# Optimization experiments

Measured on AMD Instinct MI355X. Metric: run time of the kernel, lower is better.

The kernel has to match this reference:

```python
"""Hybrid bidirectional encoder trunk (DEPTH layers) applied with the same weights to two request groups.

Each layer:
  h = RMSNorm_pre(x)
  one combined input projection of h -> columns for
     mixer A: global GQA with per-head RMS-normalised q/k and 2-D axial rotary over the token grid
     mixer B: windowed GQA (|t-s| <= 128) with a learned per-head sink logit, 1-D rotary
     mixer C: Hawk/Griffin recurrent branch: centred width-4 depthwise conv -> bidirectional RG-LRU,
              multiplied by a GeLU gate branch
     per-channel merge gates (one D_MODEL-wide sigmoid gate per branch)
  each branch -> its own D_MODEL-wide projection, gated sum, one output projection
  x = x + RMSNorm_post(mixer_out)
  x = x + RMSNorm_post2(SquaredReLU-MLP(RMSNorm_pre2(x)))

Inputs : x_prompt (BATCH, SEQ, D_MODEL), x_sample (DEC_BATCH, DEC_SEQ, D_MODEL), per-layer weights stacked on a
         leading DEPTH axis.
Outputs: (y_prompt (BATCH, SEQ, D_MODEL), y_sample (DEC_BATCH, DEC_SEQ, D_MODEL)).
"""
import jax, jax.numpy as jnp
from jax import lax

D_MODEL = 2048
BATCH = 4
SEQ = 8192
DEPTH = 4
DEC_BATCH = 2
DEC_SEQ = 8192

HEAD_DIM = 128
A_HEADS = 8
A_KV = 2
B_HEADS = 8
B_KV = 2
C_WIDTH = 1024
C_BLOCKS = 8
C_BLOCK_W = C_WIDTH // C_BLOCKS
CONV_W = 4
LRU_C = 8.0
MIX_W = 1024
N_BRANCH = 3
FF = 4 * D_MODEL
WINDOW = 128
Q_BLOCK = 128
GRID_W = 64
ROPE_THETA = 10000.0
EPS = 1e-6

SPLIT_SIZES = (A_HEADS * HEAD_DIM, A_KV * HEAD_DIM, A_KV * HEAD_DIM,
               B_HEADS * HEAD_DIM, B_KV * HEAD_DIM, B_KV * HEAD_DIM,
               C_WIDTH, C_WIDTH, N_BRANCH * D_MODEL)
IN_W = 1024 + 256 + 256 + 1024 + 256 + 256 + 1024 + 1024 + 3 * 2048


def _rms_norm(x, g):
    xf = x.astype(jnp.float32)
    y = xf * lax.rsqrt(jnp.mean(jnp.square(xf), axis=-1, keepdims=True) + EPS)
    return (y * g.astype(jnp.float32)).astype(x.dtype)


def _rope_angles_1d(s):
    t = jnp.arange(s, dtype=jnp.float32)
    inv = ROPE_THETA ** (-jnp.arange(0, HEAD_DIM, 2, dtype=jnp.float32) / HEAD_DIM)
    return t[:, None] * inv[None, :]


def _rope_angles_axial(s):
    rows = s // GRID_W
    row = jnp.repeat(jnp.arange(rows, dtype=jnp.float32), GRID_W)
    col = jnp.tile(jnp.arange(GRID_W, dtype=jnp.float32), rows)
    half = HEAD_DIM // 2
    inv = ROPE_THETA ** (-jnp.arange(0, half, 2, dtype=jnp.float32) / half)
    return jnp.concatenate([row[:, None] * inv[None, :], col[:, None] * inv[None, :]], axis=-1)


def _apply_rope(x, ang):
    cos = jnp.cos(ang)[None, :, None, :]
    sin = jnp.sin(ang)[None, :, None, :]
    x1, x2 = jnp.split(x.astype(jnp.float32), 2, axis=-1)
    return jnp.concatenate([x1 * cos - x2 * sin, x2 * cos + x1 * sin], axis=-1).astype(x.dtype)


def _global_attention(q, k, v):
    b, s, h, d = q.shape
    kvh = k.shape[2]
    g = h // kvh
    nb = s // Q_BLOCK
    scale = d ** -0.5
    qb = q.reshape(b, nb, Q_BLOCK, kvh, g, d).transpose(1, 0, 2, 3, 4, 5)

    def block(qi):
        sc = jnp.einsum('bqhgd,bkhd->bhgqk', qi, k, preferred_element_type=jnp.float32) * scale
        p = jax.nn.softmax(sc, axis=-1)
        return jnp.einsum('bhgqk,bkhd->bqhgd', p.astype(v.dtype), v)

    o = lax.map(block, qb)
    return o.transpose(1, 0, 2, 3, 4, 5).reshape(b, s, h * d)


def _window_attention(q, k, v, sink):
    b, s, h, d = q.shape
    kvh = k.shape[2]
    g = h // kvh
    nb = s // Q_BLOCK
    scale = d ** -0.5
    pad = ((0, 0), (Q_BLOCK, Q_BLOCK), (0, 0), (0, 0))
    kp = jnp.pad(k, pad)
    vp = jnp.pad(v, pad)

    def bands(t):
        return jnp.concatenate(
            [t[:, o * Q_BLOCK: o * Q_BLOCK + s].reshape(b, nb, Q_BLOCK, kvh, d) for o in range(3)], axis=2)

    kb = bands(kp)
    vb = bands(vp)
    qb = q.reshape(b, nb, Q_BLOCK, kvh, g, d)
    sc = jnp.einsum('bnqhgd,bnkhd->bnhgqk', qb, kb, preferred_element_type=jnp.float32) * scale
    blk = jnp.arange(nb)[:, None, None] * Q_BLOCK
    qpos = blk + jnp.arange(Q_BLOCK)[None, :, None]
    kpos = blk - Q_BLOCK + jnp.arange(3 * Q_BLOCK)[None, None, :]
    valid = (jnp.abs(qpos - kpos) <= WINDOW) & (kpos >= 0) & (kpos < s)
    sc = jnp.where(valid[None, :, None, None], sc, -jnp.inf)
    sk = sink.astype(jnp.float32).reshape(kvh, g)[None, None, :, :, None, None]
    m = jnp.maximum(jnp.max(sc, axis=-1, keepdims=True), sk)
    e = jnp.exp(sc - m)
    p = e / (jnp.sum(e, axis=-1, keepdims=True) + jnp.exp(sk - m))
    o = jnp.einsum('bnhgqk,bnkhd->bnqhgd', p.astype(v.dtype), vb)
    return o.reshape(b, s, h * d)


def _lru_combine(c1, c2):
    a1, b1 = c1
    a2, b2 = c2
    return a1 * a2, a2 * b1 + b2


def _rglru_branch(xc, yc, conv_w, conv_b, gate_r_w, gate_r_b, gate_i_w, gate_i_b, lru_lambda):
    b, s, c = xc.shape
    left = CONV_W // 2
    xp = jnp.pad(xc, ((0, 0), (left, CONV_W - 1 - left), (0, 0)))
    u = conv_b
    for j in range(CONV_W):
        u = u + xp[:, j:j + s] * conv_w[j]
    ub = u.reshape(b, s, C_BLOCKS, C_BLOCK_W)
    uf = u.astype(jnp.float32)

    def direction(dd, reverse):
        r = jax.nn.sigmoid((jnp.einsum('bsnc,nce->bsne', ub, gate_r_w[dd]).reshape(b, s, c)
                            + gate_r_b[dd]).astype(jnp.float32))
        i = jax.nn.sigmoid((jnp.einsum('bsnc,nce->bsne', ub, gate_i_w[dd]).reshape(b, s, c)
                            + gate_i_b[dd]).astype(jnp.float32))
        log_a = LRU_C * r * jax.nn.log_sigmoid(lru_lambda[dd].astype(jnp.float32))
        a = jnp.exp(log_a)
        drive = jnp.sqrt(-jnp.expm1(2.0 * log_a)) * (i * uf)
        _, hs = lax.associative_scan(_lru_combine, (a, drive), axis=1, reverse=reverse)
        return hs

    hsum = direction(0, False) + direction(1, True)
    return (hsum * jax.nn.gelu(yc.astype(jnp.float32), approximate=True)).astype(xc.dtype)


def _mixer(h, p):
    b, s, _ = h.shape
    proj = h @ p['w_in']
    parts = []
    off = 0
    for sz in SPLIT_SIZES:
        parts.append(proj[..., off:off + sz])
        off += sz
    qa, ka, va, qb, kb, vb, xc, yc, gates = parts

    ang_ax = _rope_angles_axial(s)
    qa = _apply_rope(_rms_norm(qa.reshape(b, s, A_HEADS, HEAD_DIM), p['q_norm_a']), ang_ax)
    ka = _apply_rope(_rms_norm(ka.reshape(b, s, A_KV, HEAD_DIM), p['k_norm_a']), ang_ax)
    oa = _global_attention(qa, ka, va.reshape(b, s, A_KV, HEAD_DIM))

    ang_1d = _rope_angles_1d(s)
    qb = _apply_rope(qb.reshape(b, s, B_HEADS, HEAD_DIM), ang_1d)
    kb = _apply_rope(kb.reshape(b, s, B_KV, HEAD_DIM), ang_1d)
    ob = _window_attention(qb, kb, vb.reshape(b, s, B_KV, HEAD_DIM), p['sink_b'])

    oc = _rglru_branch(xc, yc, p['conv_w'], p['conv_b'], p['gate_r_w'], p['gate_r_b'],
                       p['gate_i_w'], p['gate_i_b'], p['lru_lambda'])

    g = jax.nn.sigmoid(gates.astype(jnp.float32)).astype(h.dtype).reshape(b, s, N_BRANCH, D_MODEL)
    wb = p['w_branch']
    merged = (g[:, :, 0] * (oa @ wb[0]) + g[:, :, 1] * (ob @ wb[1]) + g[:, :, 2] * (oc @ wb[2]))
    return merged @ p['w_out']


def _mlp(h, w_in, w_out):
    return jnp.square(jax.nn.relu(h @ w_in)) @ w_out


def _trunk(x, layers):
    for p in layers:
        x = x + _rms_norm(_mixer(_rms_norm(x, p['norm_mix_pre']), p), p['norm_mix_post'])
        x = x + _rms_norm(_mlp(_rms_norm(x, p['norm_ffn_pre']), p['w_ffn_in'], p['w_ffn_out']),
                          p['norm_ffn_post'])
    return x


def setup_inputs(seed: int = 0) -> dict:
    key = jax.random.key(seed)
    ks = jax.random.split(key, 24)
    f32 = jnp.float32
    nrm = lambda k, shape, scale: jax.random.normal(k, shape, f32) * scale
    gain = lambda k, shape: 1.0 + 0.05 * jax.random.normal(k, shape, f32)
    a_c = jax.random.uniform(ks[14], (DEPTH, 2, C_WIDTH), f32, 0.9, 0.999)
    a0 = a_c ** (1.0 / LRU_C)
    lru_lambda = jnp.log(a0) - jnp.log1p(-a0)
    return {
        'x_prompt': jax.random.normal(ks[0], (BATCH, SEQ, D_MODEL), f32),
        'x_sample': jax.random.normal(ks[1], (DEC_BATCH, DEC_SEQ, D_MODEL), f32),
        'norm_mix_pre': gain(ks[2], (DEPTH, D_MODEL)),
        'norm_mix_post': gain(ks[3], (DEPTH, D_MODEL)),
        'norm_ffn_pre': gain(ks[4], (DEPTH, D_MODEL)),
        'norm_ffn_post': gain(ks[5], (DEPTH, D_MODEL)),
        'w_in': nrm(ks[6], (DEPTH, D_MODEL, IN_W), D_MODEL ** -0.5),
        'q_norm_a': gain(ks[7], (DEPTH, HEAD_DIM)),
        'k_norm_a': gain(ks[8], (DEPTH, HEAD_DIM)),
        'sink_b': nrm(ks[9], (DEPTH, B_HEADS), 0.5),
        'conv_w': nrm(ks[10], (DEPTH, CONV_W, C_WIDTH), CONV_W ** -0.5),
        'conv_b': nrm(ks[11], (DEPTH, C_WIDTH), 0.01),
        'gate_r_w': nrm(ks[12], (DEPTH, 2, C_BLOCKS, C_BLOCK_W, C_BLOCK_W), C_BLOCK_W ** -0.5),
        'gate_r_b': nrm(ks[13], (DEPTH, 2, C_WIDTH), 0.01),
        'gate_i_w': nrm(ks[15], (DEPTH, 2, C_BLOCKS, C_BLOCK_W, C_BLOCK_W), C_BLOCK_W ** -0.5),
        'gate_i_b': nrm(ks[16], (DEPTH, 2, C_WIDTH), 0.01),
        'lru_lambda': lru_lambda,
        'w_branch': nrm(ks[17], (DEPTH, N_BRANCH, MIX_W, D_MODEL), MIX_W ** -0.5),
        'w_out': nrm(ks[18], (DEPTH, D_MODEL, D_MODEL), D_MODEL ** -0.5),
        'w_ffn_in': nrm(ks[19], (DEPTH, D_MODEL, FF), D_MODEL ** -0.5),
        'w_ffn_out': nrm(ks[20], (DEPTH, FF, D_MODEL), FF ** -0.5),
    }


def reference(x_prompt, x_sample, norm_mix_pre, norm_mix_post, norm_ffn_pre, norm_ffn_post, w_in,
              q_norm_a, k_norm_a, sink_b, conv_w, conv_b, gate_r_w, gate_r_b, gate_i_w, gate_i_b,
              lru_lambda, w_branch, w_out, w_ffn_in, w_ffn_out):
    layers = [dict(norm_mix_pre=norm_mix_pre[l], norm_mix_post=norm_mix_post[l],
                   norm_ffn_pre=norm_ffn_pre[l], norm_ffn_post=norm_ffn_post[l],
                   w_in=w_in[l], q_norm_a=q_norm_a[l], k_norm_a=k_norm_a[l], sink_b=sink_b[l],
                   conv_w=conv_w[l], conv_b=conv_b[l], gate_r_w=gate_r_w[l], gate_r_b=gate_r_b[l],
                   gate_i_w=gate_i_w[l], gate_i_b=gate_i_b[l], lru_lambda=lru_lambda[l],
                   w_branch=w_branch[l], w_out=w_out[l], w_ffn_in=w_ffn_in[l], w_ffn_out=w_ffn_out[l])
              for l in range(DEPTH)]
    y_prompt = _trunk(x_prompt, layers)
    y_sample = _trunk(x_sample, layers)
    return (y_prompt, y_sample)
```

## Files before the change

kernel.hip:

```cpp
#include <hip/hip_runtime.h>
#include <cstdio>
#include <cstdint>

#ifndef PH_MASK
#define PH_MASK 0xFFF
#endif
#ifndef SUBMASK
#define SUBMASK 7
#endif
#ifndef SD_A
#define SD_A 2
#endif
#ifndef SD_B
#define SD_B 1
#endif
#ifndef DUP_MASK
#define DUP_MASK 0
#endif
#define NREP(i) (1 + ((DUP_MASK >> (i)) & 1))
#ifndef MK_SINGLE
#define MK_SINGLE 1
#endif

#define LAS __attribute__((address_space(3)))
#define GAS __attribute__((address_space(1)))
#define CAS __attribute__((address_space(4)))
typedef unsigned short bf16;
typedef short bf16x8 __attribute__((ext_vector_type(8)));
typedef short s16x4 __attribute__((ext_vector_type(4)));
typedef float f32x4 __attribute__((ext_vector_type(4)));
typedef float f32x2 __attribute__((ext_vector_type(2)));
typedef float f32x16 __attribute__((ext_vector_type(16)));
typedef unsigned u32x4 __attribute__((ext_vector_type(4)));
typedef unsigned u32x2 __attribute__((ext_vector_type(2)));

constexpr int DM = 2048, SEQ = 8192, NTOK = 49152, TC = 16384, NCHUNK = 3, DEPTH = 4;
constexpr int INW = 11264, PWD = 5120, GWD = 6144, FFD = 8192, MWD = 1024, HD = 128;
constexpr int QA_OFF = 0, KA_OFF = 1024, VA_OFF = 1280, QB_OFF = 1536, KB_OFF = 2560, VB_OFF = 2816, XC_OFF = 3072, YC_OFF = 4096;
constexpr int NPROMPT_TOK = 32768;
constexpr float EPS = 1e-6f;

constexpr size_t MiB = 1u << 20;
constexpr size_t WS_CTL = 0, CTL_ZERO_BYTES = 1 * MiB;
constexpr size_t WS_WIN = 2 * MiB;
constexpr size_t WS_WBR = 46 * MiB;
constexpr size_t WS_WOUT = 58 * MiB;
constexpr size_t WS_W1 = 66 * MiB;
constexpr size_t WS_W2 = 98 * MiB;
constexpr size_t WS_WG = 130 * MiB;
constexpr size_t WS_SUM = 131 * MiB;
constexpr size_t WS_CAR = 139 * MiB;
constexpr size_t WS_BRS = 143 * MiB;
constexpr size_t WS_XB = 727 * MiB;
constexpr size_t WS_RS = 919 * MiB;
constexpr size_t WS_P = 271 * MiB;
constexpr size_t WS_G = 431 * MiB;
constexpr size_t WS_O = 623 * MiB;
constexpr size_t WS_TAB1 = 719 * MiB;
constexpr size_t WS_TABA = 723 * MiB;
constexpr size_t WS_END = 920 * MiB;
constexpr int CW_BAR = 4096;

constexpr int LDS_BYTES = 147456;
constexpr int MISC_OFF = 143360;

__device__ __forceinline__ unsigned cvt_pk_bf16(float lo, float hi) { unsigned r; asm volatile("v_cvt_pk_bf16_f32 %0, %1, %2" : "=v"(r) : "v"(lo), "v"(hi)); return r; }
__device__ __forceinline__ float bf_lo(unsigned w) { return __uint_as_float(w << 16); }
__device__ __forceinline__ float bf_hi(unsigned w) { return __uint_as_float(w & 0xffff0000u); }
__device__ __forceinline__ float bf2f(bf16 b) { return __uint_as_float(((unsigned)b) << 16); }
__device__ __forceinline__ float fast_sigmoid(float v) { return __builtin_amdgcn_rcpf(1.0f + __builtin_amdgcn_exp2f(-1.4426950408889634f * v)); }
__device__ __forceinline__ float wave_sum(float v, int lane) {
#pragma unroll
    for (int o = 1; o < 64; o <<= 1) v += __int_as_float(__builtin_amdgcn_ds_bpermute((lane ^ o) << 2, __float_as_int(v)));
    return v;
}

__device__ const double ROPE_F1[64] = {
1.59154943091895346e-01, 1.37822502603982849e-01, 1.19349370211248862e-01, 1.03352296618434064e-01, 8.94994016088910133e-02, 7.75032887553740585e-02, 6.71150830052272551e-02, 5.81192674418762462e-02,
5.03292121044697269e-02, 4.35833029420947638e-02, 3.77415888468699103e-02, 3.26828760272190911e-02, 2.83022152813622411e-02, 2.45087241866802648e-02, 2.12237020815031856e-02, 1.83789966569160986e-02,
1.59154943091895339e-02, 1.37822502603982842e-02, 1.19349370211248869e-02, 1.03352296618434060e-02, 8.94994016088910202e-03, 7.75032887553740654e-03, 6.71150830052272551e-03, 5.81192674418762427e-03,
5.03292121044697286e-03, 4.35833029420947656e-03, 3.77415888468699086e-03, 3.26828760272190893e-03, 2.83022152813622403e-03, 2.45087241866802661e-03, 2.12237020815031847e-03, 1.83789966569160995e-03,
1.59154943091895335e-03, 1.37822502603982846e-03, 1.19349370211248865e-03, 1.03352296618434069e-03, 8.94994016088910115e-04, 7.75032887553740654e-04, 6.71150830052272508e-04, 5.81192674418762427e-04,
5.03292121044697243e-04, 4.35833029420947678e-04, 3.77415888468699086e-04, 3.26828760272190871e-04, 2.83022152813622381e-04, 2.45087241866802661e-04, 2.12237020815031847e-04, 1.83789966569160984e-04,
1.59154943091895346e-04, 1.37822502603982835e-04, 1.19349370211248871e-04, 1.03352296618434063e-04, 8.94994016088910088e-05, 7.75032887553740654e-05, 6.71150830052272508e-05, 5.81192674418762400e-05,
5.03292121044697243e-05, 4.35833029420947644e-05, 3.77415888468699120e-05, 3.26828760272190871e-05, 2.83022152813622381e-05, 2.45087241866802641e-05, 2.12237020815031861e-05, 1.83789966569160984e-05 };
__device__ const double ROPE_FA[32] = {
1.59154943091895346e-01, 1.19349370211248862e-01, 8.94994016088910133e-02, 6.71150830052272551e-02, 5.03292121044697269e-02, 3.77415888468699103e-02, 2.83022152813622411e-02, 2.12237020815031856e-02,
1.59154943091895339e-02, 1.19349370211248869e-02, 8.94994016088910202e-03, 6.71150830052272551e-03, 5.03292121044697286e-03, 3.77415888468699086e-03, 2.83022152813622403e-03, 2.12237020815031847e-03,
1.59154943091895335e-03, 1.19349370211248865e-03, 8.94994016088910115e-04, 6.71150830052272508e-04, 5.03292121044697243e-04, 3.77415888468699086e-04, 2.83022152813622381e-04, 2.12237020815031847e-04,
1.59154943091895346e-04, 1.19349370211248871e-04, 8.94994016088910088e-05, 6.71150830052272508e-05, 5.03292121044697243e-05, 3.77415888468699120e-05, 2.83022152813622381e-05, 2.12237020815031861e-05 };

namespace pg8 {
typedef unsigned short bf16_t;
constexpr int BM = 256, BK = 64, HALF = 128, HTB = HALF * BK * 2, STAGE_BYTES = 8 * HTB, NXCD = 8, WGM = 8;
__host__ __device__ __forceinline__ int lds_byte(int r, int c) { const int st = (r >> 4) * 2 + (c >> 5), rr = r & 15, cc = c & 31, ob = rr * 64 + cc * 2; return st * 1024 + (ob ^ (((ob >> 9) & 1) << 5)); }
__host__ __device__ __forceinline__ void stage_rc(int b, int& R, int& C) { const int st = b / 1024, sb = b % 1024, swz = sb ^ (((sb >> 9) & 1) << 5); R = (st >> 1) * 16 + swz / 64; C = (st & 1) * 32 + (swz % 64) / 2; }
__host__ __device__ __forceinline__ int perm32(int rho) { const int n = rho >> 4, i = rho & 15; return 8 * (i >> 2) + 4 * n + (i & 3); }

struct Unit { int pm, pn, ka, kb, sub; };
struct Gemm { const bf16_t* A; const bf16_t* Bt; int K; };

struct StaticOrder {
    int nM, nN, nwg, G, c;
    __device__ void init(int M, int N, int G_, int c_) { nM = M / BM; nN = N / BM; nwg = nM * nN; G = G_; c = c_; }
    __device__ bool next(int i, Unit& u) const {
        const long L = (long)i * G + c; if (L >= nwg) return false;
        int wgid = (int)L; { const int q = nwg / NXCD, r = nwg % NXCD, xcd = wgid % NXCD, off = wgid / NXCD; wgid = (xcd < r ? xcd * (q + 1) : r * (q + 1) + (xcd - r) * q) + off; }
        const int nig = WGM * nN, gid = wgid / nig, fm = gid * WGM, gsz = (nM - fm) < WGM ? (nM - fm) : WGM;
        u.pm = fm + ((wgid % nig) % gsz); u.pn = (wgid % nig) / gsz; u.ka = u.pm; u.kb = u.pn; u.sub = 0; return true;
    }
};
struct BranchOrder {
    StaticOrder base; int npanel;
    __device__ bool next(int i, Unit& u) const {
        const int t = i / 3, s = i - 3 * t; if (!base.next(t, u)) return false;
        u.sub = s; u.ka = s * npanel + u.pm; u.kb = s * 8 + u.pn; return true;
    }
};

struct EpiIn {
    static constexpr bool PERM = true;
    bf16_t* P; bf16_t* G; const float* rs;
    __device__ __forceinline__ void operator()(const f32x4 (&acc)[2][2][4][2], const Unit& u, int wr, int wc, int fr_, int fq) const {
        int fr = fr_; asm volatile("" : "+v"(fr));
        const int row0 = u.pm * BM + wr * 64 + fr; const bool gate = u.pn >= 20;
        bf16_t* base = gate ? G : P; const int ldc = gate ? GWD : PWD; const int col0 = (gate ? u.pn - 20 : u.pn) * BM + wc * 32 + 8 * fq;
#pragma unroll
        for (int ai = 0; ai < 2; ++ai)
#pragma unroll
            for (int m = 0; m < 4; ++m) { bf16_t* rowp = base + (size_t)(row0 + ai * HALF + m * 16) * ldc + col0; const float rsv = rs[row0 + ai * HALF + m * 16];
#pragma unroll
                for (int bj = 0; bj < 2; ++bj) { f32x4 v0 = acc[ai][bj][m][0] * rsv, v1 = acc[ai][bj][m][1] * rsv;
                    if (gate) {
#pragma unroll
                        for (int j = 0; j < 4; ++j) { v0[j] = fast_sigmoid(v0[j]); v1[j] = fast_sigmoid(v1[j]); } }
                    u32x4 w; w.x = cvt_pk_bf16(v0[0], v0[1]); w.y = cvt_pk_bf16(v0[2], v0[3]); w.z = cvt_pk_bf16(v1[0], v1[1]); w.w = cvt_pk_bf16(v1[2], v1[3]);
                    *(u32x4*)(rowp + bj * HALF) = w; } }
    }
};
struct EpiBr {
    static constexpr bool PERM = true;
    const bf16_t* G; bf16_t* OUT; float* scratch;
    __device__ __forceinline__ void operator()(const f32x4 (&acc)[2][2][4][2], const Unit& u, int wr, int wc, int fr_, int fq) const {
        int fr = fr_; asm volatile("" : "+v"(fr));
        const int row0 = u.pm * BM + wr * 64 + fr, col0 = u.pn * BM + wc * 32 + 8 * fq; const int sub = u.sub;
        GAS f32x4* sp = (GAS f32x4*)scratch + ((wr * 4 + wc) * 64 + fq * 16 + fr);
#pragma unroll
        for (int ai = 0; ai < 2; ++ai)
#pragma unroll
            for (int m = 0; m < 4; ++m) { const size_t row = (size_t)(row0 + ai * HALF + m * 16);
#pragma unroll
                for (int bj = 0; bj < 2; ++bj) { const int idx = (((ai * 4 + m) * 2 + bj) * 2) * 512;
                    const u32x4 gw = *(const u32x4*)(G + row * GWD + sub * DM + col0 + bj * HALF);
                    f32x4 v0 = acc[ai][bj][m][0] * (f32x4){bf_lo(gw.x), bf_hi(gw.x), bf_lo(gw.y), bf_hi(gw.y)};
                    f32x4 v1 = acc[ai][bj][m][1] * (f32x4){bf_lo(gw.z), bf_hi(gw.z), bf_lo(gw.w), bf_hi(gw.w)};
                    if (sub > 0) { v0 += sp[idx]; v1 += sp[idx + 512]; }
                    if (sub < 2) { sp[idx] = v0; sp[idx + 512] = v1; }
                    else { u32x4 w; w.x = cvt_pk_bf16(v0[0], v0[1]); w.y = cvt_pk_bf16(v0[2], v0[3]); w.z = cvt_pk_bf16(v1[0], v1[1]); w.w = cvt_pk_bf16(v1[2], v1[3]);
                        *(u32x4*)(OUT + row * DM + col0 + bj * HALF) = w; } }
                asm volatile("" ::: "memory"); }
    }
};
struct EpiBf16 {
    static constexpr bool PERM = true;
    bf16_t* O; int ldc;
    __device__ __forceinline__ void operator()(const f32x4 (&acc)[2][2][4][2], const Unit& u, int wr, int wc, int fr_, int fq) const {
        int fr = fr_; asm volatile("" : "+v"(fr));
        const int row0 = u.pm * BM + wr * 64 + fr, col0 = u.pn * BM + wc * 32 + 8 * fq;
#pragma unroll
        for (int ai = 0; ai < 2; ++ai)
#pragma unroll
            for (int m = 0; m < 4; ++m) { bf16_t* rowp = O + (size_t)(row0 + ai * HALF + m * 16) * ldc + col0;
#pragma unroll
                for (int bj = 0; bj < 2; ++bj) { const f32x4 v0 = acc[ai][bj][m][0], v1 = acc[ai][bj][m][1];
                    u32x4 w; w.x = cvt_pk_bf16(v0[0], v0[1]); w.y = cvt_pk_bf16(v0[2], v0[3]); w.z = cvt_pk_bf16(v1[0], v1[1]); w.w = cvt_pk_bf16(v1[2], v1[3]);
                    *(u32x4*)(rowp + bj * HALF) = w; } }
    }
};
struct EpiRelu2 {
    static constexpr bool PERM = true;
    bf16_t* O; int ldc; const float* rs;
    __device__ __forceinline__ void operator()(const f32x4 (&acc)[2][2][4][2], const Unit& u, int wr, int wc, int fr_, int fq) const {
        int fr = fr_; asm volatile("" : "+v"(fr));
        const int row0 = u.pm * BM + wr * 64 + fr, col0 = u.pn * BM + wc * 32 + 8 * fq;
#pragma unroll
        for (int ai = 0; ai < 2; ++ai)
#pragma unroll
            for (int m = 0; m < 4; ++m) { bf16_t* rowp = O + (size_t)(row0 + ai * HALF + m * 16) * ldc + col0; const float rsv = rs[row0 + ai * HALF + m * 16];
#pragma unroll
                for (int bj = 0; bj < 2; ++bj) { f32x4 v0 = acc[ai][bj][m][0], v1 = acc[ai][bj][m][1];
#pragma unroll
                    for (int j = 0; j < 4; ++j) { const float a = fmaxf(v0[j] * rsv, 0.f), b = fmaxf(v1[j] * rsv, 0.f); v0[j] = a * a; v1[j] = b * b; }
                    u32x4 w; w.x = cvt_pk_bf16(v0[0], v0[1]); w.y = cvt_pk_bf16(v0[2], v0[3]); w.z = cvt_pk_bf16(v1[0], v1[1]); w.w = cvt_pk_bf16(v1[2], v1[3]);
                    *(u32x4*)(rowp + bj * HALF) = w; } }
    }
};

template <class Epi, class Sched, bool ALIGN_EPI = true>
__device__ __forceinline__ void gemm_phase(LAS unsigned char* lds, const Gemm g, const Sched& S, const Epi& E) {
    int tid_ = threadIdx.x; asm volatile("" : "+v"(tid_));
    const int tid = tid_, wid = __builtin_amdgcn_readfirstlane(tid >> 6), lane = tid & 63, wr = wid >> 2, wc = wid & 3, fr = lane & 15, fq = lane >> 4;
    const int K = g.K, nt = K / BK;
    unsigned voffA[2], voffB[2];
#pragma unroll
    for (int i = 0; i < 2; ++i) { int R, C; stage_rc(tid * 16 + i * 8192, R, C); const int Rb = Epi::PERM ? ((R & ~31) + perm32(R & 31)) : R;
        voffA[i] = (unsigned)(R * K + C) * 2u; voffB[i] = (unsigned)(Rb * K + C) * 2u; }
    const size_t kstep = (size_t)(BK * 2);
    const size_t hstep = (size_t)HALF * K * 2;
    const size_t tstep = 2 * hstep;
    const unsigned ldsw = (unsigned)wid * 1024u;
    const int aoff = lds_byte(wr * 64 + fr, fq * 8), boff = lds_byte(wc * 32 + fr, fq * 8);
#define PG8_SA(b, h) (((b) * 2 + (h)) * HTB)
#define PG8_SB(b, h) ((4 + (b) * 2 + (h)) * HTB)
#define PG8_STAGE(bufoff, gbase, voff) do { _Pragma("unroll") for (int _i = 0; _i < 2; ++_i) \
        __builtin_amdgcn_global_load_lds((const unsigned*)((const char*)(gbase) + (voff)[_i]), (LAS unsigned*)(lds + (bufoff) + ldsw + _i * 8192), 16, 0, 0); } while (0)
#define PG8_LDA(dst, b, h) do { _Pragma("unroll") for (int m = 0; m < 4; ++m) _Pragma("unroll") for (int k = 0; k < 2; ++k) dst[m][k] = *(const LAS bf16x8*)(lds + PG8_SA(b, h) + aoff + m * 2048 + k * 1024); } while (0)
#define PG8_LDB(dst, b, h) do { _Pragma("unroll") for (int n = 0; n < 2; ++n) _Pragma("unroll") for (int k = 0; k < 2; ++k) dst[n][k] = *(const LAS bf16x8*)(lds + PG8_SB(b, h) + boff + n * 2048 + k * 1024); } while (0)
#define PG8_MMA(ai, bj, At, Bt) do { __builtin_amdgcn_s_setprio(1); _Pragma("unroll") for (int m = 0; m < 4; ++m) _Pragma("unroll") for (int n = 0; n < 2; ++n) _Pragma("unroll") for (int k = 0; k < 2; ++k) \
        acc[ai][bj][m][n] = __builtin_amdgcn_mfma_f32_16x16x32_bf16(Bt[n][k], At[m][k], acc[ai][bj][m][n], 0, 0, 0); __builtin_amdgcn_s_setprio(0); } while (0)
#define PG8_WAIT_V(n) asm volatile("s_waitcnt vmcnt(" #n ")" ::: "memory")
#define PG8_WAIT_L(n) asm volatile("s_waitcnt lgkmcnt(" #n ")" ::: "memory")
#define PG8_BAR __builtin_amdgcn_s_barrier()
#define PG8_SCHED __builtin_amdgcn_sched_barrier(0)
    Unit cur, nxt; int ui = 0;
    if (!S.next(0, cur)) return;
    f32x4 acc[2][2][4][2];
#pragma unroll
    for (int a = 0; a < 2; ++a)
#pragma unroll
        for (int b = 0; b < 2; ++b)
#pragma unroll
            for (int m = 0; m < 4; ++m)
#pragma unroll
                for (int n = 0; n < 2; ++n) acc[a][b][m][n] = (f32x4){0.f, 0.f, 0.f, 0.f};
    bf16x8 At[4][2], B0[2][2], B1[2][2];
    const char* cA = (const char*)g.A + (size_t)cur.ka * tstep; const char* cB = (const char*)g.Bt + (size_t)cur.kb * tstep;
    PG8_STAGE(PG8_SB(0, 0), cB, voffB); PG8_STAGE(PG8_SB(0, 1), cB + hstep, voffB); PG8_STAGE(PG8_SA(0, 0), cA, voffA); PG8_STAGE(PG8_SA(0, 1), cA + hstep, voffA);
    if (wr == 1) PG8_BAR;
    PG8_WAIT_V(2); PG8_BAR;
    PG8_STAGE(PG8_SB(1, 0), cB + kstep, voffB); PG8_STAGE(PG8_SA(1, 0), cA + kstep, voffA); PG8_STAGE(PG8_SB(1, 1), cB + hstep + kstep, voffB);
    PG8_WAIT_V(6); PG8_BAR;
    for (;;) {
        const bool has_next = S.next(ui + 1, nxt);
        const char* nA = has_next ? (const char*)g.A + (size_t)nxt.ka * tstep : cA; const char* nB = has_next ? (const char*)g.Bt + (size_t)nxt.kb * tstep : cB;
        for (int t = 0; t < nt; t += 2) {
            const bool last = (t == nt - 2);
            const char* a1 = cA + (size_t)(t + 1) * kstep;
            const char* a2 = last ? nA : cA + (size_t)(t + 2) * kstep; const char* b2 = last ? nB : cB + (size_t)(t + 2) * kstep;
            const char* a3 = a2 + kstep; const char* b3 = b2 + kstep;
            PG8_LDB(B0, 0, 0); PG8_LDB(B1, 0, 1); PG8_SCHED; PG8_LDA(At, 0, 0); PG8_STAGE(PG8_SA(1, 1), a1 + hstep, voffA);
            PG8_WAIT_V(8); PG8_WAIT_L(0); PG8_BAR; PG8_MMA(0, 0, At, B0); PG8_MMA(0, 1, At, B1); PG8_BAR; PG8_SCHED;
            PG8_LDA(At, 0, 1); PG8_STAGE(PG8_SB(0, 0), b2, voffB); PG8_STAGE(PG8_SB(0, 1), b2 + hstep, voffB); PG8_STAGE(PG8_SA(0, 0), a2, voffA);
            PG8_WAIT_V(8); PG8_WAIT_L(0); PG8_BAR; PG8_MMA(1, 0, At, B0); PG8_MMA(1, 1, At, B1); PG8_BAR; PG8_SCHED;
            PG8_LDB(B0, 1, 0); PG8_LDB(B1, 1, 1); PG8_SCHED; PG8_LDA(At, 1, 0); PG8_STAGE(PG8_SA(0, 1), a2 + hstep, voffA);
            PG8_WAIT_V(8); PG8_WAIT_L(0); PG8_BAR; PG8_MMA(0, 0, At, B0); PG8_MMA(0, 1, At, B1); PG8_BAR; PG8_SCHED;
            PG8_LDA(At, 1, 1); PG8_STAGE(PG8_SB(1, 0), b3, voffB); PG8_STAGE(PG8_SB(1, 1), b3 + hstep, voffB); PG8_STAGE(PG8_SA(1, 0), a3, voffA);
            PG8_WAIT_V(8); PG8_WAIT_L(0); PG8_BAR; PG8_MMA(1, 0, At, B0); PG8_MMA(1, 1, At, B1); PG8_BAR; PG8_SCHED;
        }
        if constexpr (ALIGN_EPI) { if (wr == 0) PG8_BAR; }
        E(acc, cur, wr, wc, fr, fq);
        if (!has_next) break;
#pragma unroll
        for (int a = 0; a < 2; ++a)
#pragma unroll
            for (int b = 0; b < 2; ++b)
#pragma unroll
                for (int m = 0; m < 4; ++m)
#pragma unroll
                    for (int n = 0; n < 2; ++n) acc[a][b][m][n] = (f32x4){0.f, 0.f, 0.f, 0.f};
        cur = nxt; cA = nA; cB = nB; ++ui;
        if constexpr (ALIGN_EPI) { if (wr == 1) PG8_BAR; }
    }
    PG8_WAIT_V(0);
    if constexpr (!ALIGN_EPI) { if (wr == 0) PG8_BAR; }
    PG8_BAR;
#undef PG8_SA
#undef PG8_SB
#undef PG8_STAGE
#undef PG8_LDA
#undef PG8_LDB
#undef PG8_MMA
#undef PG8_WAIT_V
#undef PG8_WAIT_L
#undef PG8_BAR
#undef PG8_SCHED
}
}

namespace att {
constexpr int D = 128, NW = 8, QBLK = 32, KVBLK = 64;
constexpr float SCALE = 0.088388347648318440f;
constexpr float THR = 8.f;
constexpr int LDQ = PWD, LDK = PWD, LDO = MWD;
constexpr int SHM_V = KVBLK * D * 2, SHM_K = KVBLK * D * 2;
constexpr int OST_PITCH = 272;
constexpr int OST_OFF = 2 * SHM_V + 2 * SHM_K + NW * 64 * 4;
constexpr int ATT_LDS = OST_OFF + NW * 32 * OST_PITCH;
#define KSWZ(row, colB) ((row) * 256 + ((colB) ^ (((row) & 7) << 4)))
#define SBAR() __builtin_amdgcn_sched_barrier(0)
__device__ __forceinline__ int crow(int r, int hi) { return (r & 3) + 8 * (r >> 2) + 4 * hi; }

template <bool MASKED>
__device__ __forceinline__ void partialSM(f32x16& p0, f32x16& p1, float& m_reg, float& mn, float& alpha, int mbase) {
  constexpr float C = SCALE * 1.4426950408889634f;
  if constexpr (MASKED) {
    const float ninf = -__builtin_inff();
#pragma unroll
    for (int r = 0; r < 16; ++r) { const int c = (r & 3) + 8 * (r >> 2);
      p0[r] = ((unsigned)(mbase - c) <= 256u) ? p0[r] : ninf;
      p1[r] = ((unsigned)(mbase - c - 32) <= 256u) ? p1[r] : ninf; }
  }
  float pmax = p0[0];
#pragma unroll
  for (int r = 1; r < 16; ++r) pmax = fmaxf(pmax, p0[r]);
#pragma unroll
  for (int r = 0; r < 16; ++r) pmax = fmaxf(pmax, p1[r]);
  { auto rr = __builtin_amdgcn_permlane32_swap(__float_as_uint(pmax), __float_as_uint(pmax), false, false);
    pmax = fmaxf(__uint_as_float(rr[0]), __uint_as_float(rr[1])); }
  if (__builtin_expect(__all(pmax - m_reg <= THR / SCALE), 1)) { mn = m_reg; alpha = 1.f; }
  else { mn = fmaxf(m_reg, pmax); alpha = __builtin_amdgcn_exp2f((m_reg - mn) * C); m_reg = mn; }
  float mnC = -mn * C;
#pragma unroll
// ... 436 lines not shown
        if constexpr (PASS == 3) {
            __syncthreads();
#pragma unroll
            for (int hf = 0; hf < 2; ++hf) { const int t = t0 + 32 * hf; const size_t row = rowbase + tile * 64 + t;
                const u32x4 y4 = yw[hf];
                const float y[8] = {bf_lo(y4.x), bf_hi(y4.x), bf_lo(y4.y), bf_hi(y4.y), bf_lo(y4.z), bf_hi(y4.z), bf_lo(y4.w), bf_hi(y4.w)};
                const LAS float* hp = AD + t * 128 + c8;
                float o[8];
#pragma unroll
                for (int j = 0; j < 8; ++j) { const float z = 0.7978845608028654f * (y[j] + 0.044715f * y[j] * y[j] * y[j]);
                    o[j] = hp[j] * (y[j] * fast_sigmoid(2.0f * z)); }
                if constexpr (DIR == 1) { const u32x4 p4 = ow[hf]; o[0] += bf_lo(p4.x); o[1] += bf_hi(p4.x); o[2] += bf_lo(p4.y); o[3] += bf_hi(p4.y); o[4] += bf_lo(p4.z); o[5] += bf_hi(p4.z); o[6] += bf_lo(p4.w); o[7] += bf_hi(p4.w); }
                u32x4 w; w.x = cvt_pk_bf16(o[0], o[1]); w.y = cvt_pk_bf16(o[2], o[3]); w.z = cvt_pk_bf16(o[4], o[5]); w.w = cvt_pk_bf16(o[6], o[7]);
                *(u32x4*)(OC + row * MWD + cg8) = w; }
        }
    }
#undef C_LOADX
    if constexpr (PASS == 1) { if (tid < 128) SUM[((size_t)(seq * NSPAN + sp) * 2 + DIR) * MWD + nb * 128 + tid] = (f32x2){pp, hh}; }
    __syncthreads();
}

__global__ void __launch_bounds__(512, 2) mk_fwd(Args args) {
    extern __shared__ __attribute__((aligned(16))) unsigned char lds_raw[];
    LAS unsigned char* lds = (LAS unsigned char*)lds_raw;
    {
        volatile LAS unsigned* MISC = (volatile LAS unsigned*)(lds + MISC_OFF);
        for (int u = threadIdx.x; u < (LDS_BYTES - MISC_OFF) / 4; u += 512) MISC[u] = 0u;
        __syncthreads();
    }
#if MK_SINGLE
    XcdBarrier bar = xcd_barrier_post((unsigned*)(args.ws + WS_CTL) + CW_BAR, (volatile LAS unsigned*)(lds + MISC_OFF) + 8);
#define GRID_BAR() xcd_barrier(bar)
#else
#define GRID_BAR() do {} while (0)
#endif
    const int lo = args.lo, hi = args.hi;
    int step = 0;
#define RUN(k) (lo <= (k) && (k) < hi)
#define SEAM(k) do { if (RUN((k) + 1)) GRID_BAR(); } while (0)
#define PHASE_ENTER() int tid = threadIdx.x; asm volatile("" : "+v"(tid)); int bx = blockIdx.x; asm volatile("" : "+s"(bx)); int G = gridDim.x; asm volatile("" : "+s"(G)); const int NGW = G * 8; (void)NGW; \
    const int lane = tid & 63, wave = __builtin_amdgcn_readfirstlane(tid >> 6), gw = bx * 8 + wave; \
    const CAS Args* ap = (const CAS Args*)__builtin_amdgcn_kernarg_segment_ptr(); asm volatile("" : "+s"(ap)); \
    unsigned char* ws = ap->ws; float* out = ap->out; (void)lane; (void)gw; (void)out; \
    bf16* const P = (bf16*)(ws + WS_P); bf16* const Y = (bf16*)(ws + WS_P); bf16* const GT = (bf16*)(ws + WS_G); bf16* const O = (bf16*)(ws + WS_O); bf16* const HID = (bf16*)(ws + WS_G); \
    (void)P; (void)Y; (void)GT; (void)O; (void)HID

    for (int l = 0; l < DEPTH; ++l) {
        { const int k = step++; if (RUN(k) && ((PH_MASK >> 0) & 1)) { PHASE_ENTER(); for (int rep_ = 0; rep_ < NREP(0); ++rep_) phase_weights(ap, ws, l, lds, gw, NGW, wave, lane);
            if (l == 0) {
                rope_tables((f32x2*)(ws + WS_TAB1), (f32x2*)(ws + WS_TABA), bx * 512 + tid, G * 512);
                for (int row = gw; row < NTOK; row += NGW) entry_row(x_in_row(ap->in[0], ap->in[1], row), (bf16*)(ws + WS_XB) + (size_t)row * DM, (float*)(ws + WS_RS) + row, lane); }
            SEAM(k); } }
        for (int c = 0; c < NCHUNK; ++c) {
            const int row0 = c * TC;
            #define XBC ((bf16*)(ws + WS_XB) + (size_t)c * TC * DM)
            #define RSC ((float*)(ws + WS_RS) + (size_t)c * TC)
            #define MRG ((bf16*)(ws + WS_P + 64 * MiB))
            { const int k = step++; if (RUN(k) && ((PH_MASK >> 2) & 1)) { PHASE_ENTER();
                pg8::Gemm g{XBC, (bf16*)(ws + WS_WIN), DM}; pg8::StaticOrder S; S.init(TC, INW, G, bx); pg8::EpiIn E{P, GT, RSC};
                for (int rep_ = 0; rep_ < NREP(2); ++rep_) pg8::gemm_phase<pg8::EpiIn, pg8::StaticOrder>(lds, g, S, E);
                SEAM(k); } }
            { const int k = step++; if (RUN(k) && ((PH_MASK >> 3) & 1)) { PHASE_ENTER();
                const float* kn = ap->in[8] + (size_t)l * HD;
                for (int m = gw; m < TC; m += NGW) { const int pos = m & (SEQ - 1); krope_token(P + (size_t)m * PWD, (const f32x2*)(ws + WS_TABA) + pos * 64, (const f32x2*)(ws + WS_TAB1) + pos * 64, kn, lane); }
                CParams cp{ap->in[10] + (size_t)l * 4 * MWD, ap->in[11] + (size_t)l * MWD, ap->in[13] + (size_t)l * 2 * MWD, ap->in[15] + (size_t)l * 2 * MWD, ap->in[16] + (size_t)l * 2 * MWD, (bf16*)(ws + WS_WG)};
                for (int rep_ = 0; rep_ < NREP(3); ++rep_) for (int u = bx; u < 2 * 8 * NSPAN; u += G) { const int sp = u & (NSPAN - 1), nb = (u >> 4) & 7, seq = u >> 7;
                    c_sweep<1, 0>(lds, P, nullptr, cp, (f32x2*)(ws + WS_SUM), seq, nb, sp); c_sweep<1, 1>(lds, P, nullptr, cp, (f32x2*)(ws + WS_SUM), seq, nb, sp); }
                SEAM(k); } }
            { const int k = step++; if (RUN(k) && ((PH_MASK >> 5) & 1)) {
                if (SUBMASK & 1) { PHASE_ENTER(); const int xcd = bx & 7, rank = bx >> 3, nrank = G >> 3; for (int rep_ = 0; rep_ < NREP(12); ++rep_) for (int i = rank; i < 64; i += nrank) {
                    const int seq = xcd >> 2, kvh = (xcd >> 1) & 1, head = kvh * 4 + (xcd & 1) * 2 + (i >> 5), qb = i & 31;
                    const bf16* Qb = P + (size_t)(seq * SEQ + qb * 256) * PWD + QA_OFF + head * HD;
                    const bf16* Kh = P + (size_t)(seq * SEQ) * PWD + KA_OFF + kvh * HD; const bf16* Vh = P + (size_t)(seq * SEQ) * PWD + VA_OFF + kvh * HD;
                    att::attn_unit<0, SD_A>(Qb, Kh, Vh, O + (size_t)(seq * SEQ + qb * 256) * MWD + head * HD, SEQ / 64, 0, 0.f, (char*)lds_raw, (const f32x2*)(ws + WS_TABA) + qb * 256 * 64, ap->in[7] + (size_t)l * HD);
                } }
                if (SUBMASK & 2) { PHASE_ENTER(); const int xcd = bx & 7, rank = bx >> 3, nrank = G >> 3; for (int rep_ = 0; rep_ < NREP(13); ++rep_) for (int i = rank; i < 64; i += nrank) {
                    const int seq = xcd >> 2, kvh = (xcd >> 1) & 1, head = kvh * 4 + (xcd & 1) * 2 + (i >> 5), qb = i & 31;
                    const int k0 = (qb == 0) ? 0 : qb * 256 - 128, k1 = (qb == 31) ? SEQ : qb * 256 + 384;
                    const bf16* Qb = P + (size_t)(seq * SEQ + qb * 256) * PWD + QB_OFF + head * HD;
                    const bf16* Kh = P + (size_t)(seq * SEQ + k0) * PWD + KB_OFF + kvh * HD; const bf16* Vh = P + (size_t)(seq * SEQ + k0) * PWD + VB_OFF + kvh * HD;
                    att::attn_unit<1, SD_B>(Qb, Kh, Vh, O + (size_t)TC * MWD + (size_t)(seq * SEQ + qb * 256) * MWD + head * HD, (k1 - k0) / 64, qb * 256 - k0, ap->in[9][l * 8 + head], (char*)lds_raw, (const f32x2*)(ws + WS_TAB1) + qb * 256 * 64, nullptr);
                } }
                if (SUBMASK & 4) { PHASE_ENTER();
                CParams cp{ap->in[10] + (size_t)l * 4 * MWD, ap->in[11] + (size_t)l * MWD, ap->in[13] + (size_t)l * 2 * MWD, ap->in[15] + (size_t)l * 2 * MWD, ap->in[16] + (size_t)l * 2 * MWD, (bf16*)(ws + WS_WG)};
                for (int rep_ = 0; rep_ < NREP(14); ++rep_) for (int u = bx; u < 2 * 8 * NSPAN; u += G) { const int sp = u & (NSPAN - 1), nb = (u >> 4) & 7, seq = u >> 7;
                    c_sweep<3, 0>(lds, P, O + (size_t)2 * TC * MWD, cp, (f32x2*)(ws + WS_SUM), seq, nb, sp); c_sweep<3, 1>(lds, P, O + (size_t)2 * TC * MWD, cp, (f32x2*)(ws + WS_SUM), seq, nb, sp); } }
                SEAM(k); } }
            { const int k = step++; if (RUN(k) && ((PH_MASK >> 6) & 1)) { PHASE_ENTER();
                pg8::Gemm g{O, (bf16*)(ws + WS_WBR), MWD}; pg8::BranchOrder S; S.base.init(TC, DM, G, bx); S.npanel = TC / 256;
                pg8::EpiBr E{GT, MRG, (float*)(ws + WS_BRS) + (size_t)bx * 65536};
                for (int rep_ = 0; rep_ < NREP(6); ++rep_) pg8::gemm_phase<pg8::EpiBr, pg8::BranchOrder>(lds, g, S, E);
                SEAM(k); } }
            { const int k = step++; if (RUN(k) && ((PH_MASK >> 7) & 1)) { PHASE_ENTER();
                pg8::Gemm g{MRG, (bf16*)(ws + WS_WOUT), DM}; pg8::StaticOrder S; S.init(TC, DM, G, bx); pg8::EpiBf16 E{Y, DM};
                for (int rep_ = 0; rep_ < NREP(7); ++rep_) pg8::gemm_phase<pg8::EpiBf16, pg8::StaticOrder>(lds, g, S, E);
                SEAM(k); } }
            { const int k = step++; if (RUN(k) && ((PH_MASK >> 8) & 1)) { PHASE_ENTER();
                const float* g1 = ap->in[3] + (size_t)l * DM;
                for (int m = gw; m < TC; m += NGW) resid_norm_row<false>(Y + (size_t)m * DM, XBC + (size_t)m * DM, g1, RSC + m, nullptr, lane);
                SEAM(k); } }
            { const int k = step++; if (RUN(k) && ((PH_MASK >> 9) & 1)) { PHASE_ENTER();
                pg8::Gemm g{XBC, (bf16*)(ws + WS_W1), DM}; pg8::StaticOrder S; S.init(TC, FFD, G, bx); pg8::EpiRelu2 E{HID, FFD, RSC};
                for (int rep_ = 0; rep_ < NREP(9); ++rep_) pg8::gemm_phase<pg8::EpiRelu2, pg8::StaticOrder>(lds, g, S, E);
                SEAM(k); } }
            { const int k = step++; if (RUN(k) && ((PH_MASK >> 10) & 1)) { PHASE_ENTER();
                pg8::Gemm g{HID, (bf16*)(ws + WS_W2), FFD}; pg8::StaticOrder S; S.init(TC, DM, G, bx); pg8::EpiBf16 E{Y, DM};
                for (int rep_ = 0; rep_ < NREP(10); ++rep_) pg8::gemm_phase<pg8::EpiBf16, pg8::StaticOrder>(lds, g, S, E);
                SEAM(k); } }
            { const int k = step++; if (RUN(k) && ((PH_MASK >> 11) & 1)) { PHASE_ENTER();
                const float* g1 = ap->in[5] + (size_t)l * DM;
                if (l + 1 < DEPTH) { for (int m = gw; m < TC; m += NGW) resid_norm_row<false>(Y + (size_t)m * DM, XBC + (size_t)m * DM, g1, RSC + m, nullptr, lane); }
                else { for (int m = gw; m < TC; m += NGW) resid_norm_row<true>(Y + (size_t)m * DM, XBC + (size_t)m * DM, g1, nullptr, out + (size_t)(row0 + m) * DM, lane); }
                SEAM(k); } }
        }
    }
#undef RUN
#undef SEAM
}
constexpr int NSTEPS = DEPTH * (1 + NCHUNK * 9);

extern "C" void kernel_launch(void* const* d_in, const int* in_sizes, int n_in, void* d_out, int out_size, void* d_ws, size_t ws_size, hipStream_t stream) {
    static int grid = 0;
    if (grid == 0) {
        if (n_in != 21 || out_size != NTOK * DM || ws_size < WS_END) { fprintf(stderr, "kernel_launch: unexpected shapes (n_in %d out %d ws %zu)\n", n_in, out_size, ws_size); grid = -1; return; }
        int dev = 0, cus = 0, per_cu = 0;
        if (hipGetDevice(&dev) != hipSuccess || hipDeviceGetAttribute(&cus, hipDeviceAttributeMultiprocessorCount, dev) != hipSuccess) { grid = -1; return; }
        if (hipFuncSetAttribute((const void*)mk_fwd, hipFuncAttributeMaxDynamicSharedMemorySize, LDS_BYTES) != hipSuccess) { fprintf(stderr, "kernel_launch: hipFuncSetAttribute failed\n"); grid = -1; return; }
        if (hipOccupancyMaxActiveBlocksPerMultiprocessor(&per_cu, (const void*)mk_fwd, 512, LDS_BYTES) != hipSuccess || per_cu < 1) { fprintf(stderr, "kernel_launch: occupancy query says %d\n", per_cu); }
        (void)hipGetLastError();
        grid = cus;
    }
    if (grid < 0) return;
    if (hipMemsetAsync((char*)d_ws + WS_CTL, 0, CTL_ZERO_BYTES, stream) != hipSuccess) return;
    Args a{};
    for (int i = 0; i < 21; ++i) a.in[i] = (const float*)d_in[i];
    a.out = (float*)d_out; a.ws = (unsigned char*)d_ws;
#if MK_SINGLE
    a.lo = 0; a.hi = NSTEPS;
    hipLaunchKernelGGL(mk_fwd, dim3(grid), dim3(512), LDS_BYTES, stream, a);
#else
    for (int s = 0; s < NSTEPS; ++s) { a.lo = s; a.hi = s + 1; hipLaunchKernelGGL(mk_fwd, dim3(grid), dim3(512), LDS_BYTES, stream, a); }
#endif
    const hipError_t le = hipPeekAtLastError();
// ... 3 lines not shown
```

Baseline: 33.42 ms.

## Process tokens in two uneven chunks and keep branch sums in registers

```diff
diff --git a/kernel.hip b/kernel.hip
--- a/kernel.hip
+++ b/kernel.hip
@@ -34,7 +34,7 @@
 typedef unsigned u32x4 __attribute__((ext_vector_type(4)));
 typedef unsigned u32x2 __attribute__((ext_vector_type(2)));
 
-constexpr int DM = 2048, SEQ = 8192, NTOK = 49152, TC = 16384, NCHUNK = 3, DEPTH = 4;
+constexpr int DM = 2048, SEQ = 8192, NTOK = 49152, TCMAX = 32768, NCHUNK = 2, DEPTH = 4;
 constexpr int INW = 11264, PWD = 5120, GWD = 6144, FFD = 8192, MWD = 1024, HD = 128;
 constexpr int QA_OFF = 0, KA_OFF = 1024, VA_OFF = 1280, QB_OFF = 1536, KB_OFF = 2560, VB_OFF = 2816, XC_OFF = 3072, YC_OFF = 4096;
 constexpr int NPROMPT_TOK = 32768;
@@ -49,16 +49,15 @@
 constexpr size_t WS_W2 = 98 * MiB;
 constexpr size_t WS_WG = 130 * MiB;
 constexpr size_t WS_SUM = 131 * MiB;
-constexpr size_t WS_CAR = 139 * MiB;
 constexpr size_t WS_BRS = 143 * MiB;
-constexpr size_t WS_XB = 727 * MiB;
-constexpr size_t WS_RS = 919 * MiB;
-constexpr size_t WS_P = 271 * MiB;
-constexpr size_t WS_G = 431 * MiB;
-constexpr size_t WS_O = 623 * MiB;
-constexpr size_t WS_TAB1 = 719 * MiB;
-constexpr size_t WS_TABA = 723 * MiB;
-constexpr size_t WS_END = 920 * MiB;
+constexpr size_t WS_P = 207 * MiB;
+constexpr size_t WS_G = 527 * MiB;
+constexpr size_t WS_O = 911 * MiB;
+constexpr size_t WS_TAB1 = 1103 * MiB;
+constexpr size_t WS_TABA = 1107 * MiB;
+constexpr size_t WS_XB = 1111 * MiB;
+constexpr size_t WS_RS = 1303 * MiB;
+constexpr size_t WS_END = 1304 * MiB;
 constexpr int CW_BAR = 4096;
 
 constexpr int LDS_BYTES = 147456;
@@ -121,7 +120,7 @@
 struct EpiIn {
     static constexpr bool PERM = true;
     bf16_t* P; bf16_t* G; const float* rs;
-    __device__ __forceinline__ void operator()(const f32x4 (&acc)[2][2][4][2], const Unit& u, int wr, int wc, int fr_, int fq) const {
+    __device__ __forceinline__ bool operator()(f32x4 (&acc)[2][2][4][2], const Unit& u, int wr, int wc, int fr_, int fq) const {
         int fr = fr_; asm volatile("" : "+v"(fr));
         const int row0 = u.pm * BM + wr * 64 + fr; const bool gate = u.pn >= 20;
         bf16_t* base = gate ? G : P; const int ldc = gate ? GWD : PWD; const int col0 = (gate ? u.pn - 20 : u.pn) * BM + wc * 32 + 8 * fq;
@@ -136,35 +135,41 @@
                         for (int j = 0; j < 4; ++j) { v0[j] = fast_sigmoid(v0[j]); v1[j] = fast_sigmoid(v1[j]); } }
                     u32x4 w; w.x = cvt_pk_bf16(v0[0], v0[1]); w.y = cvt_pk_bf16(v0[2], v0[3]); w.z = cvt_pk_bf16(v1[0], v1[1]); w.w = cvt_pk_bf16(v1[2], v1[3]);
                     *(u32x4*)(rowp + bj * HALF) = w; } }
+        return true;
     }
 };
 struct EpiBr {
     static constexpr bool PERM = true;
-    const bf16_t* G; bf16_t* OUT; float* scratch;
-    __device__ __forceinline__ void operator()(const f32x4 (&acc)[2][2][4][2], const Unit& u, int wr, int wc, int fr_, int fq) const {
+    const bf16_t* G; bf16_t* OUT;
+    __device__ __forceinline__ bool operator()(f32x4 (&acc)[2][2][4][2], const Unit& u, int wr, int wc, int fr_, int fq) const {
         int fr = fr_; asm volatile("" : "+v"(fr));
         const int row0 = u.pm * BM + wr * 64 + fr, col0 = u.pn * BM + wc * 32 + 8 * fq; const int sub = u.sub;
-        GAS f32x4* sp = (GAS f32x4*)scratch + ((wr * 4 + wc) * 64 + fq * 16 + fr);
 #pragma unroll
         for (int ai = 0; ai < 2; ++ai)
 #pragma unroll
             for (int m = 0; m < 4; ++m) { const size_t row = (size_t)(row0 + ai * HALF + m * 16);
 #pragma unroll
-                for (int bj = 0; bj < 2; ++bj) { const int idx = (((ai * 4 + m) * 2 + bj) * 2) * 512;
+                for (int bj = 0; bj < 2; ++bj) {
                     const u32x4 gw = *(const u32x4*)(G + row * GWD + sub * DM + col0 + bj * HALF);
-                    f32x4 v0 = acc[ai][bj][m][0] * (f32x4){bf_lo(gw.x), bf_hi(gw.x), bf_lo(gw.y), bf_hi(gw.y)};
-                    f32x4 v1 = acc[ai][bj][m][1] * (f32x4){bf_lo(gw.z), bf_hi(gw.z), bf_lo(gw.w), bf_hi(gw.w)};
-                    if (sub > 0) { v0 += sp[idx]; v1 += sp[idx + 512]; }
-                    if (sub < 2) { sp[idx] = v0; sp[idx + 512] = v1; }
-                    else { u32x4 w; w.x = cvt_pk_bf16(v0[0], v0[1]); w.y = cvt_pk_bf16(v0[2], v0[3]); w.z = cvt_pk_bf16(v1[0], v1[1]); w.w = cvt_pk_bf16(v1[2], v1[3]);
+                    f32x4 s0 = {fmaxf(bf_lo(gw.x), 1e-30f), fmaxf(bf_hi(gw.x), 1e-30f), fmaxf(bf_lo(gw.y), 1e-30f), fmaxf(bf_hi(gw.y), 1e-30f)};
+                    f32x4 s1 = {fmaxf(bf_lo(gw.z), 1e-30f), fmaxf(bf_hi(gw.z), 1e-30f), fmaxf(bf_lo(gw.w), 1e-30f), fmaxf(bf_hi(gw.w), 1e-30f)};
+                    if (sub < 2) {
+                        const u32x4 gn = *(const u32x4*)(G + row * GWD + (sub + 1) * DM + col0 + bj * HALF);
+                        s0 *= (f32x4){__builtin_amdgcn_rcpf(fmaxf(bf_lo(gn.x), 1e-30f)), __builtin_amdgcn_rcpf(fmaxf(bf_hi(gn.x), 1e-30f)), __builtin_amdgcn_rcpf(fmaxf(bf_lo(gn.y), 1e-30f)), __builtin_amdgcn_rcpf(fmaxf(bf_hi(gn.y), 1e-30f))};
+                        s1 *= (f32x4){__builtin_amdgcn_rcpf(fmaxf(bf_lo(gn.z), 1e-30f)), __builtin_amdgcn_rcpf(fmaxf(bf_hi(gn.z), 1e-30f)), __builtin_amdgcn_rcpf(fmaxf(bf_lo(gn.w), 1e-30f)), __builtin_amdgcn_rcpf(fmaxf(bf_hi(gn.w), 1e-30f))};
+                        acc[ai][bj][m][0] *= s0; acc[ai][bj][m][1] *= s1;
+                    } else {
+                        const f32x4 v0 = acc[ai][bj][m][0] * s0, v1 = acc[ai][bj][m][1] * s1;
+                        u32x4 w; w.x = cvt_pk_bf16(v0[0], v0[1]); w.y = cvt_pk_bf16(v0[2], v0[3]); w.z = cvt_pk_bf16(v1[0], v1[1]); w.w = cvt_pk_bf16(v1[2], v1[3]);
                         *(u32x4*)(OUT + row * DM + col0 + bj * HALF) = w; } }
                 asm volatile("" ::: "memory"); }
+        return sub == 2;
     }
 };
 struct EpiBf16 {
     static constexpr bool PERM = true;
     bf16_t* O; int ldc;
-    __device__ __forceinline__ void operator()(const f32x4 (&acc)[2][2][4][2], const Unit& u, int wr, int wc, int fr_, int fq) const {
+    __device__ __forceinline__ bool operator()(f32x4 (&acc)[2][2][4][2], const Unit& u, int wr, int wc, int fr_, int fq) const {
         int fr = fr_; asm volatile("" : "+v"(fr));
         const int row0 = u.pm * BM + wr * 64 + fr, col0 = u.pn * BM + wc * 32 + 8 * fq;
 #pragma unroll
@@ -175,12 +180,13 @@
                 for (int bj = 0; bj < 2; ++bj) { const f32x4 v0 = acc[ai][bj][m][0], v1 = acc[ai][bj][m][1];
                     u32x4 w; w.x = cvt_pk_bf16(v0[0], v0[1]); w.y = cvt_pk_bf16(v0[2], v0[3]); w.z = cvt_pk_bf16(v1[0], v1[1]); w.w = cvt_pk_bf16(v1[2], v1[3]);
                     *(u32x4*)(rowp + bj * HALF) = w; } }
+        return true;
     }
 };
 struct EpiRelu2 {
     static constexpr bool PERM = true;
     bf16_t* O; int ldc; const float* rs;
-    __device__ __forceinline__ void operator()(const f32x4 (&acc)[2][2][4][2], const Unit& u, int wr, int wc, int fr_, int fq) const {
+    __device__ __forceinline__ bool operator()(f32x4 (&acc)[2][2][4][2], const Unit& u, int wr, int wc, int fr_, int fq) const {
         int fr = fr_; asm volatile("" : "+v"(fr));
         const int row0 = u.pm * BM + wr * 64 + fr, col0 = u.pn * BM + wc * 32 + 8 * fq;
 #pragma unroll
@@ -193,6 +199,7 @@
                     for (int j = 0; j < 4; ++j) { const float a = fmaxf(v0[j] * rsv, 0.f), b = fmaxf(v1[j] * rsv, 0.f); v0[j] = a * a; v1[j] = b * b; }
                     u32x4 w; w.x = cvt_pk_bf16(v0[0], v0[1]); w.y = cvt_pk_bf16(v0[2], v0[3]); w.z = cvt_pk_bf16(v1[0], v1[1]); w.w = cvt_pk_bf16(v1[2], v1[3]);
                     *(u32x4*)(rowp + bj * HALF) = w; } }
+        return true;
     }
 };
 
@@ -258,8 +265,9 @@
             PG8_WAIT_V(8); PG8_WAIT_L(0); PG8_BAR; PG8_MMA(1, 0, At, B0); PG8_MMA(1, 1, At, B1); PG8_BAR; PG8_SCHED;
         }
         if constexpr (ALIGN_EPI) { if (wr == 0) PG8_BAR; }
-        E(acc, cur, wr, wc, fr, fq);
+        const bool reset = E(acc, cur, wr, wc, fr, fq);
         if (!has_next) break;
+        if (reset) {
 #pragma unroll
         for (int a = 0; a < 2; ++a)
 #pragma unroll
@@ -268,6 +276,7 @@
                 for (int m = 0; m < 4; ++m)
 #pragma unroll
                     for (int n = 0; n < 2; ++n) acc[a][b][m][n] = (f32x4){0.f, 0.f, 0.f, 0.f};
+        }
         cur = nxt; cA = nA; cB = nB; ++ui;
         if constexpr (ALIGN_EPI) { if (wr == 1) PG8_BAR; }
     }
@@ -810,10 +819,10 @@
                 for (int row = gw; row < NTOK; row += NGW) entry_row(x_in_row(ap->in[0], ap->in[1], row), (bf16*)(ws + WS_XB) + (size_t)row * DM, (float*)(ws + WS_RS) + row, lane); }
             SEAM(k); } }
         for (int c = 0; c < NCHUNK; ++c) {
-            const int row0 = c * TC;
-            #define XBC ((bf16*)(ws + WS_XB) + (size_t)c * TC * DM)
-            #define RSC ((float*)(ws + WS_RS) + (size_t)c * TC)
-            #define MRG ((bf16*)(ws + WS_P + 64 * MiB))
+            const int row0 = c ? 32768 : 0, nseq = c ? 2 : 4, TC = nseq * SEQ;
+            #define XBC ((bf16*)(ws + WS_XB) + (size_t)row0 * DM)
+            #define RSC ((float*)(ws + WS_RS) + (size_t)row0)
+            #define MRG ((bf16*)(ws + WS_P + 128 * MiB))
             { const int k = step++; if (RUN(k) && ((PH_MASK >> 2) & 1)) { PHASE_ENTER();
                 pg8::Gemm g{XBC, (bf16*)(ws + WS_WIN), DM}; pg8::StaticOrder S; S.init(TC, INW, G, bx); pg8::EpiIn E{P, GT, RSC};
                 for (int rep_ = 0; rep_ < NREP(2); ++rep_) pg8::gemm_phase<pg8::EpiIn, pg8::StaticOrder>(lds, g, S, E);
@@ -822,18 +831,18 @@
                 const float* kn = ap->in[8] + (size_t)l * HD;
                 for (int m = gw; m < TC; m += NGW) { const int pos = m & (SEQ - 1); krope_token(P + (size_t)m * PWD, (const f32x2*)(ws + WS_TABA) + pos * 64, (const f32x2*)(ws + WS_TAB1) + pos * 64, kn, lane); }
                 CParams cp{ap->in[10] + (size_t)l * 4 * MWD, ap->in[11] + (size_t)l * MWD, ap->in[13] + (size_t)l * 2 * MWD, ap->in[15] + (size_t)l * 2 * MWD, ap->in[16] + (size_t)l * 2 * MWD, (bf16*)(ws + WS_WG)};
-                for (int rep_ = 0; rep_ < NREP(3); ++rep_) for (int u = bx; u < 2 * 8 * NSPAN; u += G) { const int sp = u & (NSPAN - 1), nb = (u >> 4) & 7, seq = u >> 7;
+                for (int rep_ = 0; rep_ < NREP(3); ++rep_) for (int u = bx; u < nseq * 8 * NSPAN; u += G) { const int sp = u & (NSPAN - 1), nb = (u >> 4) & 7, seq = u >> 7;
                     c_sweep<1, 0>(lds, P, nullptr, cp, (f32x2*)(ws + WS_SUM), seq, nb, sp); c_sweep<1, 1>(lds, P, nullptr, cp, (f32x2*)(ws + WS_SUM), seq, nb, sp); }
                 SEAM(k); } }
             { const int k = step++; if (RUN(k) && ((PH_MASK >> 5) & 1)) {
-                if (SUBMASK & 1) { PHASE_ENTER(); const int xcd = bx & 7, rank = bx >> 3, nrank = G >> 3; for (int rep_ = 0; rep_ < NREP(12); ++rep_) for (int i = rank; i < 64; i += nrank) {
-                    const int seq = xcd >> 2, kvh = (xcd >> 1) & 1, head = kvh * 4 + (xcd & 1) * 2 + (i >> 5), qb = i & 31;
+                if (SUBMASK & 1) { PHASE_ENTER(); const int xcd = bx & 7, rank = bx >> 3, nrank = G >> 3; for (int rep_ = 0; rep_ < NREP(12); ++rep_) for (int i = rank; i < 32 * nseq; i += nrank) {
+                    const int uid = xcd * 32 * nseq + i, seq = uid >> 8, head = (uid >> 5) & 7, kvh = head >> 2, qb = uid & 31;
                     const bf16* Qb = P + (size_t)(seq * SEQ + qb * 256) * PWD + QA_OFF + head * HD;
                     const bf16* Kh = P + (size_t)(seq * SEQ) * PWD + KA_OFF + kvh * HD; const bf16* Vh = P + (size_t)(seq * SEQ) * PWD + VA_OFF + kvh * HD;
                     att::attn_unit<0, SD_A>(Qb, Kh, Vh, O + (size_t)(seq * SEQ + qb * 256) * MWD + head * HD, SEQ / 64, 0, 0.f, (char*)lds_raw, (const f32x2*)(ws + WS_TABA) + qb * 256 * 64, ap->in[7] + (size_t)l * HD);
                 } }
-                if (SUBMASK & 2) { PHASE_ENTER(); const int xcd = bx & 7, rank = bx >> 3, nrank = G >> 3; for (int rep_ = 0; rep_ < NREP(13); ++rep_) for (int i = rank; i < 64; i += nrank) {
-                    const int seq = xcd >> 2, kvh = (xcd >> 1) & 1, head = kvh * 4 + (xcd & 1) * 2 + (i >> 5), qb = i & 31;
+                if (SUBMASK & 2) { PHASE_ENTER(); const int xcd = bx & 7, rank = bx >> 3, nrank = G >> 3; for (int rep_ = 0; rep_ < NREP(13); ++rep_) for (int i = rank; i < 32 * nseq; i += nrank) {
+                    const int uid = xcd * 32 * nseq + i, seq = uid >> 8, head = (uid >> 5) & 7, kvh = head >> 2, qb = uid & 31;
                     const int k0 = (qb == 0) ? 0 : qb * 256 - 128, k1 = (qb == 31) ? SEQ : qb * 256 + 384;
                     const bf16* Qb = P + (size_t)(seq * SEQ + qb * 256) * PWD + QB_OFF + head * HD;
                     const bf16* Kh = P + (size_t)(seq * SEQ + k0) * PWD + KB_OFF + kvh * HD; const bf16* Vh = P + (size_t)(seq * SEQ + k0) * PWD + VB_OFF + kvh * HD;
@@ -841,12 +850,12 @@
                 } }
                 if (SUBMASK & 4) { PHASE_ENTER();
                 CParams cp{ap->in[10] + (size_t)l * 4 * MWD, ap->in[11] + (size_t)l * MWD, ap->in[13] + (size_t)l * 2 * MWD, ap->in[15] + (size_t)l * 2 * MWD, ap->in[16] + (size_t)l * 2 * MWD, (bf16*)(ws + WS_WG)};
-                for (int rep_ = 0; rep_ < NREP(14); ++rep_) for (int u = bx; u < 2 * 8 * NSPAN; u += G) { const int sp = u & (NSPAN - 1), nb = (u >> 4) & 7, seq = u >> 7;
+                for (int rep_ = 0; rep_ < NREP(14); ++rep_) for (int u = bx; u < nseq * 8 * NSPAN; u += G) { const int sp = u & (NSPAN - 1), nb = (u >> 4) & 7, seq = u >> 7;
                     c_sweep<3, 0>(lds, P, O + (size_t)2 * TC * MWD, cp, (f32x2*)(ws + WS_SUM), seq, nb, sp); c_sweep<3, 1>(lds, P, O + (size_t)2 * TC * MWD, cp, (f32x2*)(ws + WS_SUM), seq, nb, sp); } }
                 SEAM(k); } }
             { const int k = step++; if (RUN(k) && ((PH_MASK >> 6) & 1)) { PHASE_ENTER();
                 pg8::Gemm g{O, (bf16*)(ws + WS_WBR), MWD}; pg8::BranchOrder S; S.base.init(TC, DM, G, bx); S.npanel = TC / 256;
-                pg8::EpiBr E{GT, MRG, (float*)(ws + WS_BRS) + (size_t)bx * 65536};
+                pg8::EpiBr E{GT, MRG};
                 for (int rep_ = 0; rep_ < NREP(6); ++rep_) pg8::gemm_phase<pg8::EpiBr, pg8::BranchOrder>(lds, g, S, E);
                 SEAM(k); } }
             { const int k = step++; if (RUN(k) && ((PH_MASK >> 7) & 1)) { PHASE_ENTER();
```

Result: no change. 32.81 ms (-1.8%).
